# Kernel tuning notes

Measured on AMD Instinct MI355X. Metric: run time of the kernel, lower is better.

## Reference

```python
"""One inference step (DEPTH layers) of a hybrid chunk-causal streaming encoder.

Each layer: RMSNorm -> ONE combined input projection whose columns are split between
two parallel head groups (Hymba-style): (A) HGRN2 gated linear recurrence with state
expansion and learned per-layer forget lower bound, (B) differential attention (two
softmax maps, learned lambda, chunk-causal mask, no positional encoding). The head
groups' outputs are concatenated and go through ONE output projection, then a residual add,
RMSNorm -> squared-ReLU MLP -> residual add. One final RMSNorm.

Inputs:
  x_prompt   (BATCH, SEQ, D_MODEL)        first SEQ frames of BATCH new streams (pos 0..SEQ-1)
  x_sample   (DEC_BATCH, DEC_SEQ, D_MODEL) next frames of running streams (pos PAST_LEN..)
  cache_k    (DEPTH, DEC_BATCH, PAST_LEN, ATT_HEADS, 2*ATT_DH)  [K1|K2] rows of past frames
  cache_v    (DEPTH, DEC_BATCH, PAST_LEN, ATT_HEADS, ATT_DV)    V rows of past frames
  state_hgrn (DEPTH, DEC_BATCH, HG_HEADS, HG_DK, HG_DV)         HGRN2 recurrent matrix state
  + weights.
Outputs (tuple):
  y_prompt   (BATCH, SEQ, D_MODEL)
  y_sample   (DEC_BATCH, DEC_SEQ, D_MODEL)
  new_k_prompt (DEPTH, BATCH, SEQ, ATT_HEADS, 2*ATT_DH)
  new_v_prompt (DEPTH, BATCH, SEQ, ATT_HEADS, ATT_DV)
  new_state_prompt (DEPTH, BATCH, HG_HEADS, HG_DK, HG_DV)
  new_k_sample (DEPTH, DEC_BATCH, DEC_SEQ, ATT_HEADS, 2*ATT_DH)
  new_v_sample (DEPTH, DEC_BATCH, DEC_SEQ, ATT_HEADS, ATT_DV)
  new_state_sample (DEPTH, DEC_BATCH, HG_HEADS, HG_DK, HG_DV)
"""
import math
import jax, jax.numpy as jnp
from jax import lax

D_MODEL = 2048
BATCH = 1
SEQ = 8192
DEPTH = 1
DEC_BATCH = 8
DEC_SEQ = 64
PAST_LEN = 4096

CHUNK = 64
QBLOCK = 128
MIX_WIDTH = D_MODEL
HG_WIDTH = MIX_WIDTH // 2
ATT_WIDTH = MIX_WIDTH - HG_WIDTH
HG_EXPAND = 128
HG_HEADS = HG_WIDTH // HG_EXPAND
HG_DK = HG_EXPAND
HG_DV = HG_WIDTH // HG_HEADS
ATT_HEADS = 8
ATT_DV = ATT_WIDTH // ATT_HEADS
ATT_DH = ATT_DV // 2
D_FF = 4 * D_MODEL
IN_WIDTH = 4 * HG_WIDTH + 3 * ATT_WIDTH
EPS = 1e-6
NEG_INF = -1e30


def rmsnorm(x, gain, out_dtype):
    xf = x.astype(jnp.float32)
    y = xf * lax.rsqrt(jnp.mean(xf * xf, axis=-1, keepdims=True) + EPS)
    return (y * gain.astype(jnp.float32)).astype(out_dtype)


def lambda_init_fn(layer_idx):
    return 0.8 - 0.6 * math.exp(-0.3 * layer_idx)


def gla_chunkwise(q, k, v, logf, s0):
    """Per-token gated linear recurrence S_t = diag(f_t) S_{t-1} + k_t v_t^T, o_t = S_t^T q_t,
    evaluated chunk by chunk (exact per-token causality inside each chunk).
    q,k,logf: (B,L,H,DK); v: (B,L,H,DV); s0: (B,H,DK,DV). Returns o (B,L,H,DV), S_L."""
    B, L, H, DK = q.shape
    DV = v.shape[-1]
    n = -(-L // CHUNK)
    pad = n * CHUNK - L

    def prep(a):
        a = jnp.pad(a.astype(jnp.float32), ((0, 0), (0, pad), (0, 0), (0, 0)))
        return a.reshape(B, n, CHUNK, H, a.shape[-1]).transpose(1, 0, 2, 3, 4)

    qs, ks, vs, gs = prep(q), prep(k), prep(v), prep(logf)
    causal = jnp.tril(jnp.ones((CHUNK, CHUNK), dtype=bool))[None, :, :, None, None]

    def step(S, xs):
        qc, kc, vc, gc = xs
        b = jnp.cumsum(gc, axis=1)
        o_inter = jnp.einsum('bthk,bhkv->bthv', qc * jnp.exp(b), S)
        diff = b[:, :, None] - b[:, None, :]
        decay = jnp.where(causal, jnp.exp(jnp.minimum(diff, 0.0)), 0.0)
        A = jnp.einsum('bthk,bshk,btshk->bhts', qc, kc, decay)
        o_intra = jnp.einsum('bhts,bshv->bthv', A, vc)
        b_last = b[:, -1]
        k_dec = kc * jnp.exp(b_last[:, None] - b)
        S_new = jnp.exp(b_last)[..., None] * S + jnp.einsum('bshk,bshv->bhkv', k_dec, vc)
        return S_new, o_inter + o_intra

    S_fin, o = lax.scan(step, s0.astype(jnp.float32), (qs, ks, vs, gs))
    o = o.transpose(1, 0, 2, 3, 4).reshape(B, n * CHUNK, H, DV)[:, :L]
    return o, S_fin


def diff_attn_block(q, k, v, q_pos, k_pos, lam):
    """Differential attention with chunk-causal mask.
    q: (B,Q,H,2,DH), k: (B,K,H,2,DH), v: (B,K,H,DV). Returns (B,Q,H,DV) float32."""
    s = jnp.einsum('bqhcd,bkhcd->bhcqk', q.astype(jnp.float32), k.astype(jnp.float32)) * (ATT_DH ** -0.5)
    mask = (k_pos // CHUNK)[None, :] <= (q_pos // CHUNK)[:, None]
    s = jnp.where(mask, s, NEG_INF)
    p = jax.nn.softmax(s, axis=-1)
    w = p[:, :, 0] - lam * p[:, :, 1]
    return jnp.einsum('bhqk,bkhv->bqhv', w, v.astype(jnp.float32))


def trunk_layer(x, l, s0, past_k, past_v, norm_attn, w_in, lower_bounds, hg_norm,
                lambda_q1, lambda_k1, lambda_q2, lambda_k2, subln, w_out, norm_mlp, w_up, w_down):
    B, L, _ = x.shape
    dt = x.dtype
    h = rmsnorm(x, norm_attn[l], dt)
    p = h @ w_in[l]
    o0 = 0
    hq = p[..., o0:o0 + HG_WIDTH]; o0 += HG_WIDTH
    hf = p[..., o0:o0 + HG_WIDTH]; o0 += HG_WIDTH
    hi = p[..., o0:o0 + HG_WIDTH]; o0 += HG_WIDTH
    hg = p[..., o0:o0 + HG_WIDTH]; o0 += HG_WIDTH
    aq = p[..., o0:o0 + ATT_WIDTH]; o0 += ATT_WIDTH
    ak = p[..., o0:o0 + ATT_WIDTH]; o0 += ATT_WIDTH
    av = p[..., o0:o0 + ATT_WIDTH]

    lb = jnp.cumsum(jax.nn.softmax(lower_bounds.astype(jnp.float32), axis=0), axis=0)[l]
    f = lb + (1.0 - lb) * jax.nn.sigmoid(hf.astype(jnp.float32))
    logf = jnp.log(f)
    kg = 1.0 - f
    qg = jax.nn.silu(hq)
    heads_k = lambda a: a.reshape(B, L, HG_HEADS, HG_DK)
    o_hg, s_new = gla_chunkwise(heads_k(qg), heads_k(kg), hi.reshape(B, L, HG_HEADS, HG_DV),
                                heads_k(logf), s0)
    o_hg = rmsnorm(o_hg, hg_norm[l], jnp.float32) * jax.nn.silu(
        hg.reshape(B, L, HG_HEADS, HG_DV).astype(jnp.float32))

    lam_init = lambda_init_fn(l)
    lam = (jnp.exp(jnp.sum(lambda_q1[l].astype(jnp.float32) * lambda_k1[l].astype(jnp.float32)))
           - jnp.exp(jnp.sum(lambda_q2[l].astype(jnp.float32) * lambda_k2[l].astype(jnp.float32)))
           + lam_init)
    q5 = aq.reshape(B, L, ATT_HEADS, 2, ATT_DH)
    k5 = ak.reshape(B, L, ATT_HEADS, 2, ATT_DH)
    v4 = av.reshape(B, L, ATT_HEADS, ATT_DV)
    if past_k is None:
        k_pos = jnp.arange(L)

        def blk(i):
            qb = lax.dynamic_slice_in_dim(q5, i * QBLOCK, QBLOCK, axis=1)
            q_pos = i * QBLOCK + jnp.arange(QBLOCK)
            return diff_attn_block(qb, k5, v4, q_pos, k_pos, lam)

        o_at = lax.map(blk, jnp.arange(L // QBLOCK))
        o_at = o_at.transpose(1, 0, 2, 3, 4).reshape(B, L, ATT_HEADS, ATT_DV)
    else:
        P = past_k.shape[1]
        k_all = jnp.concatenate([past_k.reshape(B, P, ATT_HEADS, 2, ATT_DH).astype(k5.dtype), k5], axis=1)
        v_all = jnp.concatenate([past_v.astype(v4.dtype), v4], axis=1)
        q_pos = P + jnp.arange(L)
        k_pos = jnp.arange(P + L)
        o_at = diff_attn_block(q5, k_all, v_all, q_pos, k_pos, lam)
    o_at = rmsnorm(o_at, subln[l], jnp.float32) * (1.0 - lam_init)

    mix = jnp.concatenate([o_hg.reshape(B, L, HG_WIDTH), o_at.reshape(B, L, ATT_WIDTH)], axis=-1).astype(dt)
    x = x + mix @ w_out[l]
    hm = rmsnorm(x, norm_mlp[l], dt)
    x = x + jnp.square(jax.nn.relu(hm @ w_up[l])) @ w_down[l]
    return x, ak.reshape(B, L, ATT_HEADS, 2 * ATT_DH), v4, s_new


def setup_inputs(seed: int = 0) -> dict:
    key = jax.random.key(seed)
    ks = jax.random.split(key, 24)
    nrm = lambda k, shape, scale: jax.random.normal(k, shape, jnp.float32) * scale
    return {
        "x_prompt": nrm(ks[0], (BATCH, SEQ, D_MODEL), 1.0),
        "x_sample": nrm(ks[1], (DEC_BATCH, DEC_SEQ, D_MODEL), 1.0),
        "cache_k": nrm(ks[2], (DEPTH, DEC_BATCH, PAST_LEN, ATT_HEADS, 2 * ATT_DH), 1.0),
        "cache_v": nrm(ks[3], (DEPTH, DEC_BATCH, PAST_LEN, ATT_HEADS, ATT_DV), 1.0),
        "state_hgrn": nrm(ks[4], (DEPTH, DEC_BATCH, HG_HEADS, HG_DK, HG_DV), 0.1),
        "norm_attn": 1.0 + nrm(ks[5], (DEPTH, D_MODEL), 0.02),
        "w_in": nrm(ks[6], (DEPTH, D_MODEL, IN_WIDTH), D_MODEL ** -0.5),
        "lower_bounds": nrm(ks[7], (DEPTH + 1, HG_WIDTH), 0.1),
        "hg_norm": 1.0 + nrm(ks[8], (DEPTH, HG_DV), 0.02),
        "lambda_q1": nrm(ks[9], (DEPTH, ATT_DH), 0.1),
        "lambda_k1": nrm(ks[10], (DEPTH, ATT_DH), 0.1),
        "lambda_q2": nrm(ks[11], (DEPTH, ATT_DH), 0.1),
        "lambda_k2": nrm(ks[12], (DEPTH, ATT_DH), 0.1),
        "subln": 1.0 + nrm(ks[13], (DEPTH, ATT_DV), 0.02),
        "w_out": nrm(ks[14], (DEPTH, MIX_WIDTH, D_MODEL), MIX_WIDTH ** -0.5),
        "norm_mlp": 1.0 + nrm(ks[15], (DEPTH, D_MODEL), 0.02),
        "w_up": nrm(ks[16], (DEPTH, D_MODEL, D_FF), D_MODEL ** -0.5),
        "w_down": nrm(ks[17], (DEPTH, D_FF, D_MODEL), D_FF ** -0.5),
        "norm_final": 1.0 + nrm(ks[18], (D_MODEL,), 0.02),
    }


def reference(x_prompt, x_sample, cache_k, cache_v, state_hgrn, norm_attn, w_in, lower_bounds,
              hg_norm, lambda_q1, lambda_k1, lambda_q2, lambda_k2, subln, w_out, norm_mlp,
              w_up, w_down, norm_final):
    xp, xs = x_prompt, x_sample
    kp_list, vp_list, sp_list, ksl, vsl, ssl = [], [], [], [], [], []
    s0_prompt = jnp.zeros((xp.shape[0], HG_HEADS, HG_DK, HG_DV), jnp.float32)
    for l in range(DEPTH):
        xp, kp, vp, sp = trunk_layer(xp, l, s0_prompt, None, None, norm_attn, w_in, lower_bounds,
                                     hg_norm, lambda_q1, lambda_k1, lambda_q2, lambda_k2, subln,
                                     w_out, norm_mlp, w_up, w_down)
        xs, k_s, v_s, s_s = trunk_layer(xs, l, state_hgrn[l], cache_k[l], cache_v[l], norm_attn, w_in,
                                        lower_bounds, hg_norm, lambda_q1, lambda_k1, lambda_q2,
                                        lambda_k2, subln, w_out, norm_mlp, w_up, w_down)
        kp_list.append(kp); vp_list.append(vp); sp_list.append(sp)
        ksl.append(k_s); vsl.append(v_s); ssl.append(s_s)
    y_prompt = rmsnorm(xp, norm_final, xp.dtype)
    y_sample = rmsnorm(xs, norm_final, xs.dtype)
    new_k_prompt = jnp.stack(kp_list, axis=0)
    new_v_prompt = jnp.stack(vp_list, axis=0)
    new_state_prompt = jnp.stack(sp_list, axis=0)
    new_k_sample = jnp.stack(ksl, axis=0)
    new_v_sample = jnp.stack(vsl, axis=0)
    new_state_sample = jnp.stack(ssl, axis=0)
    return (y_prompt, y_sample, new_k_prompt, new_v_prompt, new_state_prompt,
            new_k_sample, new_v_sample, new_state_sample)
```

## Files before the change

kernel.hip:

```cpp
#include <hip/hip_runtime.h>
#include <hip/hip_cooperative_groups.h>
#include <cstdio>
#include <cstdint>
namespace cg = cooperative_groups;
namespace pg8 {
#define PG8_LAS __attribute__((address_space(3)))
typedef unsigned short bf16_t;
typedef short bf16x8 __attribute__((ext_vector_type(8)));
typedef float f32x4 __attribute__((ext_vector_type(4)));
typedef unsigned u32x4 __attribute__((ext_vector_type(4)));
constexpr int BM = 256, BK = 64, HALF = 128, HTB = HALF * BK * 2  , STAGE_BYTES = 8 * HTB, NXCD = 8, WGM = 8;

__host__ __device__ __forceinline__ int lds_byte(int r, int c) { const int st = (r >> 4) * 2 + (c >> 5), rr = r & 15, cc = c & 31, ob = rr * 64 + cc * 2; return st * 1024 + (ob ^ (((ob >> 9) & 1) << 5)); }
__host__ __device__ __forceinline__ void stage_rc(int b, int& R, int& C) { const int st = b / 1024, sb = b % 1024, swz = sb ^ (((sb >> 9) & 1) << 5); R = (st >> 1) * 16 + swz / 64; C = (st & 1) * 32 + (swz % 64) / 2; }
__host__ __device__ __forceinline__ int perm32(int rho) { const int n = rho >> 4, i = rho & 15; return 8 * (i >> 2) + 4 * n + (i & 3); }

struct Unit { int pm, pn, k0, nt, kind; };
struct Gemm { const bf16_t* A; const bf16_t* Bt; int M, N, K; };

struct StaticOrder {
    int nM, nN, nwg, G, c, ntk;
    __host__ __device__ void init(int M, int N, int G_, int c_, int ntk_) { nM = M / BM; nN = N / BM; nwg = nM * nN; G = G_; c = c_; ntk = ntk_; }
    __host__ __device__ bool next(int i, Unit& u) const {
        const long L = (long)i * G + c; if (L >= nwg) return false;
// ... 288 lines not shown
#pragma unroll
            for (int m = 0; m < 4; ++m) { const size_t row = rbase + ai * 128 + m * 16; float ss = 0.f;
#pragma unroll
                for (int bj = 0; bj < 2; ++bj)
#pragma unroll
                    for (int n = 0; n < 2; ++n) { const size_t off = row * DM + cbase + bj * 128 + n * 16;
                        const f32x4 v = acc[ai][bj][m][n] + *(const f32x4*)(xin + off);
                        ss += (v[0] * v[0] + v[1] * v[1]) + (v[2] * v[2] + v[3] * v[3]);
                        *(f32x4*)(X2 + off) = v; u32x2 w; w.x = pk2(v[0], v[1]); w.y = pk2(v[2], v[3]); *(u32x2*)(X2B + off) = w; }
                ss += __shfl_xor(ss, 16); ss += __shfl_xor(ss, 32);
                if (fq == 0) atomicAdd(SS + row, ss); }
    }
};
struct Epi3 {
    static constexpr bool PERM = false, AFTER_DRAIN = false;
    bf16* U; const float* SS; float* PART;
    __device__ __forceinline__ void operator()(const f32x4 (&acc)[2][2][4][2], const pg8::Unit& u, int wr, int wc, int fr, int fq) const {
        if (u.kind) { store_partial(acc, u, wr, wc, fr, fq, PART, FF); return; }
        const int cbase = u.pn * 256 + wc * 32 + fq * 4, rbase = u.pm * 256 + wr * 64 + fr;
#pragma unroll
        for (int ai = 0; ai < 2; ++ai)
#pragma unroll
            for (int m = 0; m < 4; ++m) { const size_t row = rbase + ai * 128 + m * 16;
                const float rstd = __builtin_amdgcn_rsqf(__hip_atomic_load(SS + row, __ATOMIC_RELAXED, __HIP_MEMORY_SCOPE_AGENT) * (1.f / DM) + EPS);
#pragma unroll
                for (int bj = 0; bj < 2; ++bj)
#pragma unroll
                    for (int n = 0; n < 2; ++n) { f32x4 v = acc[ai][bj][m][n] * rstd;
#pragma unroll
                        for (int j = 0; j < 4; ++j) { const float t = fmaxf(v[j], 0.f); v[j] = t * t; }
                        u32x2 w; w.x = pk2(v[0], v[1]); w.y = pk2(v[2], v[3]); *(u32x2*)(U + row * FF + cbase + bj * 128 + n * 16) = w; } }
    }
};
struct Epi4 {
    static constexpr bool PERM = false, AFTER_DRAIN = false;
    const float* X2; float* Y; float* PART;
    __device__ __forceinline__ void operator()(const f32x4 (&acc)[2][2][4][2], const pg8::Unit& u, int wr, int wc, int fr, int fq) const {
        if (u.kind) { store_partial(acc, u, wr, wc, fr, fq, PART, DM); return; }
        const int cbase = u.pn * 256 + wc * 32 + fq * 4, rbase = u.pm * 256 + wr * 64 + fr;
#pragma unroll
        for (int ai = 0; ai < 2; ++ai)
#pragma unroll
            for (int m = 0; m < 4; ++m) { const size_t row = rbase + ai * 128 + m * 16;
#pragma unroll
                for (int bj = 0; bj < 2; ++bj)
#pragma unroll
                    for (int n = 0; n < 2; ++n) { const size_t off = row * DM + cbase + bj * 128 + n * 16;
                        *(f32x4*)(Y + off) = acc[ai][bj][m][n] + *(const f32x4*)(X2 + off); } }
    }
};

__device__ __forceinline__ void p0_transpose_item(const float* W, int K, int N, bf16* WT, const float* gain, LAS float* scr, int item, int lane) {
    const int nblk = N / 32, kb = item / nblk, nb = item % nblk, k0 = 64 * kb, n0 = 32 * nb;
#pragma unroll 8
    for (int i = 0; i < 32; ++i) { const int kk = 2 * i + (lane >> 5); float v = W[(size_t)(k0 + kk) * N + n0 + (lane & 31)]; if (gain) v *= gain[k0 + kk]; scr[kk * 33 + (lane & 31)] = v; }
    asm volatile("s_waitcnt lgkmcnt(0)" ::: "memory");
    const int c = lane & 7;
#pragma unroll
    for (int j = 0; j < 4; ++j) { const int n = (lane >> 3) + 8 * j; const LAS float* s = scr + (8 * c) * 33 + n;
        u32x4 o; o.x = pk2(s[0 * 33], s[1 * 33]); o.y = pk2(s[2 * 33], s[3 * 33]); o.z = pk2(s[4 * 33], s[5 * 33]); o.w = pk2(s[6 * 33], s[7 * 33]);
        *(u32x4*)(WT + (size_t)(n0 + n) * K + k0 + 8 * c) = o; }
    asm volatile("s_waitcnt lgkmcnt(0)" ::: "memory");
}

constexpr int A_KP = 272, A_VP = 320, A_KB = 64 * A_KP, A_VB = 64 * A_VP, A_STG = A_KB + A_VB, A_XOFF = 2 * A_STG, A_XP = 132;
static_assert(A_XOFF + 128 * A_XP * 4 <= LDS_BYTES - 64, "attention LDS");
__device__ __forceinline__ void attn_step(const LAS unsigned char* sb, int kaddr, int vaddr, const bf16x8 (&qf)[4], f32x16 (&o)[4], float& m_run, float& l_run, bool& rebased) {
#define A_VLOAD(V, ks) do { _Pragma("unroll") for (int dt = 0; dt < 4; ++dt) { const LAS unsigned char* va_ = sb + vaddr + (16 * (ks)) * A_VP + dt * 64; V[dt] = tr2(va_, va_ + 8 * A_VP); } } while (0)
#define A_PV(V, P) do { _Pragma("unroll") for (int dt = 0; dt < 4; ++dt) o[dt] = MFMA32(V[dt], P, o[dt]); } while (0)
#define A_SB() __builtin_amdgcn_sched_barrier(0)
    bf16x8 k0[4], k1[4];
#pragma unroll
    for (int s = 0; s < 4; ++s) { k0[s] = *(const LAS bf16x8*)(sb + kaddr + 32 * s); k1[s] = *(const LAS bf16x8*)(sb + kaddr + 32 * A_KP + 32 * s); }
    A_SB();
    f32x16 s0, s1;
#pragma unroll
    for (int i = 0; i < 16; ++i) { s0[i] = 0.f; s1[i] = 0.f; }
#pragma unroll
    for (int s = 0; s < 4; ++s) { s0 = MFMA32(k0[s], qf[s], s0); s1 = MFMA32(k1[s], qf[s], s1); }
    bf16x8 va[4], vb[4];
    A_VLOAD(va, 0);
    A_SB();
    float mx = __builtin_fmaxf(s0[0], s1[0]);
#pragma unroll
    for (int i = 1; i < 16; ++i) mx = __builtin_fmaxf(mx, __builtin_fmaxf(s0[i], s1[i]));
    mx = __builtin_fmaxf(mx, __shfl_xor(mx, 32));
    if (rebased) {
#pragma unroll
        for (int i = 0; i < 16; ++i) { s0[i] -= m_run; s1[i] -= m_run; }
        mx -= m_run;
    }
    const bool need = (mx > 32.f) || (mx < -64.f);
    if (__any(need)) {
        const float d = need ? mx : 0.f, alpha = __builtin_amdgcn_exp2f(-d);
        m_run += d; l_run *= alpha;
#pragma unroll
        for (int i = 0; i < 16; ++i) { s0[i] -= d; s1[i] -= d; }
#pragma unroll
        for (int dt = 0; dt < 4; ++dt) o[dt] = o[dt] * alpha;
        rebased = true;
    }
    float ls = 0.f;
#pragma unroll
    for (int i = 0; i < 16; ++i) { s0[i] = __builtin_amdgcn_exp2f(s0[i]); s1[i] = __builtin_amdgcn_exp2f(s1[i]); ls += s0[i] + s1[i]; }
    l_run += ls;
    bf16x8 pf[4]; pf[0] = pack8(s0, 0); pf[1] = pack8(s0, 1); pf[2] = pack8(s1, 0); pf[3] = pack8(s1, 1);
    A_SB();
    A_VLOAD(vb, 1); A_SB(); A_PV(va, pf[0]); A_SB();
    A_VLOAD(va, 2); A_SB(); A_PV(vb, pf[1]); A_SB();
    A_VLOAD(vb, 3); A_SB(); A_PV(va, pf[2]); A_SB();
    A_PV(vb, pf[3]);
#undef A_VLOAD
#undef A_PV
#undef A_SB
}

__device__ __forceinline__ void attn_unit(LAS unsigned char* lds, const bf16* qp, const bf16* kp, const bf16* vp, int ntiles,
                                          bf16* op, float lam, const float* subln, int tid, int wave, int lane) {
    const int c = wave >> 2, qt = wave & 3, r = lane & 31, hh = lane >> 5;
    const int myt = ntiles - (qt < 2 ? 1 : 0);
    bf16x8 qf[4];
    { const bf16* q = qp + (size_t)(qt * 32 + r) * HW + c * 64 + 8 * hh;
#pragma unroll
      for (int s = 0; s < 4; ++s) qf[s] = *(const bf16x8*)(q + 16 * s); }
    const int key0 = tid >> 4, ch = tid & 15;
    const size_t g0 = (size_t)key0 * HW + ch * 8, g1 = g0 + (size_t)32 * HW;
    const int lk0 = key0 * A_KP + ch * 16, lk1 = lk0 + 32 * A_KP, lv0 = A_KB + key0 * A_VP + ch * 16, lv1 = lv0 + 32 * A_VP;
    u32x4 sa0, sa1, sa2, sa3, sb0, sb1, sb2, sb3;
#define A_GLOAD(S, t) do { const size_t tb = (size_t)(t) * 64 * HW; S##0 = *(const u32x4*)(kp + tb + g0); S##1 = *(const u32x4*)(kp + tb + g1); S##2 = *(const u32x4*)(vp + tb + g0); S##3 = *(const u32x4*)(vp + tb + g1); } while (0)
#define A_LSTORE(S, b) do { LAS unsigned char* sb_ = lds + (b) * A_STG; *(LAS u32x4*)(sb_ + lk0) = S##0; *(LAS u32x4*)(sb_ + lk1) = S##1; *(LAS u32x4*)(sb_ + lv0) = S##2; *(LAS u32x4*)(sb_ + lv1) = S##3; } while (0)
    f32x16 o[4];
#pragma unroll
    for (int dt = 0; dt < 4; ++dt)
#pragma unroll
        for (int i = 0; i < 16; ++i) o[dt][i] = 0.f;
    float m_run = 0.f, l_run = 0.f; bool rebased = false;
    const int kaddr = r * A_KP + c * 128 + 16 * hh;
    const int g16 = (lane >> 4) & 1, i16 = lane & 15, tq = i16 >> 2, tp = i16 & 3;
    const int vaddr = A_KB + (4 * hh + tq) * A_VP + (g16 * 16 + 4 * tp) * 2;
    A_GLOAD(sa, 0); A_GLOAD(sb, 1); A_LSTORE(sa, 0); __syncthreads();
    for (int t = 0; t < ntiles; t += 2) {
        if (t + 2 < ntiles) A_GLOAD(sa, t + 2);
        if (t < myt) attn_step(lds, kaddr, vaddr, qf, o, m_run, l_run, rebased);
        A_LSTORE(sb, 1);
        __syncthreads();
        if (t + 3 < ntiles) A_GLOAD(sb, t + 3);
        if (t + 1 < myt) attn_step(lds + A_STG, kaddr, vaddr, qf, o, m_run, l_run, rebased);
        if (t + 2 < ntiles) A_LSTORE(sa, 0);
        __syncthreads();
    }
#undef A_GLOAD
#undef A_LSTORE
    const float lt = l_run + __shfl_xor(l_run, 32);
    const float inv = 1.f / lt;
    LAS float* X = (LAS float*)(lds + A_XOFF);
    if (c == 1) {
#pragma unroll
        for (int dt = 0; dt < 4; ++dt)
#pragma unroll
            for (int g = 0; g < 4; ++g) { f32x4 v; v[0] = o[dt][4 * g] * inv; v[1] = o[dt][4 * g + 1] * inv; v[2] = o[dt][4 * g + 2] * inv; v[3] = o[dt][4 * g + 3] * inv;
                *(LAS f32x4*)(X + (qt * 32 + r) * A_XP + dt * 32 + 8 * g + 4 * hh) = v; }
    }
    __syncthreads();
    if (c == 0) {
        float ssq = 0.f;
#pragma unroll
        for (int dt = 0; dt < 4; ++dt)
#pragma unroll
            for (int g = 0; g < 4; ++g) { const f32x4 x2 = *(const LAS f32x4*)(X + (qt * 32 + r) * A_XP + dt * 32 + 8 * g + 4 * hh);
#pragma unroll
                for (int j = 0; j < 4; ++j) { const float v = o[dt][4 * g + j] * inv - lam * x2[j]; o[dt][4 * g + j] = v; ssq += v * v; } }
        ssq += __shfl_xor(ssq, 32);
        const float rms = __builtin_amdgcn_rsqf(ssq * (1.f / 128.f) + EPS) * (1.f - LAM_INIT);
        bf16* orow = op + (size_t)(qt * 32 + r) * DM;
#pragma unroll
        for (int dt = 0; dt < 4; ++dt)
#pragma unroll
            for (int g = 0; g < 4; ++g) { const int dv = dt * 32 + 8 * g + 4 * hh; const f32x4 w = *(const f32x4*)(subln + dv);
                u32x2 pw; pw.x = pk2(o[dt][4 * g] * rms * w[0], o[dt][4 * g + 1] * rms * w[1]); pw.y = pk2(o[dt][4 * g + 2] * rms * w[2], o[dt][4 * g + 3] * rms * w[3]);
                *(u32x2*)(orow + dv) = pw; }
    }
}

constexpr int AP_ROW = 132, AP_MAP = 64 * AP_ROW;
__device__ __forceinline__ void attn_unit_s(LAS unsigned char* lds, const bf16* qp, const float* ck, const float* cv, int t0, int nc, bool has_new, const float* kn, const float* vn,
                                            float* ap, int tid, int wave, int lane) {
    const int c = wave >> 2, qt = wave & 3, r = lane & 31, hh = lane >> 5;
    const int ntiles = nc + (has_new ? 1 : 0);
    if (qt < 2) {
        bf16x8 qf[4];
        { const bf16* q = qp + (size_t)(qt * 32 + r) * HW + c * 64 + 8 * hh;
#pragma unroll
          for (int s = 0; s < 4; ++s) qf[s] = *(const bf16x8*)(q + 16 * s); }
        f32x16 o[4];
#pragma unroll
        for (int dt = 0; dt < 4; ++dt)
#pragma unroll
            for (int i = 0; i < 16; ++i) o[dt][i] = 0.f;
        float m_run = 0.f, l_run = 0.f; bool rebased = false;
        const int kaddr = r * A_KP + c * 128 + 16 * hh;
        const int g16 = (lane >> 4) & 1, i16 = lane & 15, tq = i16 >> 2, tp = i16 & 3;
        const int vaddr = A_KB + (4 * hh + tq) * A_VP + (g16 * 16 + 4 * tp) * 2;
        __syncthreads();
        for (int t = 0; t < ntiles; ++t) {
            attn_step(lds + (t & 1) * A_STG, kaddr, vaddr, qf, o, m_run, l_run, rebased);
            __syncthreads();
        }
        const float lt = l_run + __shfl_xor(l_run, 32);
        float* row = ap + (size_t)c * AP_MAP + (size_t)(qt * 32 + r) * AP_ROW;
#pragma unroll
        for (int dt = 0; dt < 4; ++dt)
#pragma unroll
            for (int g = 0; g < 4; ++g) { f32x4 v; v[0] = o[dt][4 * g]; v[1] = o[dt][4 * g + 1]; v[2] = o[dt][4 * g + 2]; v[3] = o[dt][4 * g + 3];
                *(f32x4*)(row + dt * 32 + 8 * g + 4 * hh) = v; }
        if (hh == 0) { row[128] = m_run; row[129] = lt; }
    } else {
        const int lt = c * 128 + (qt & 1) * 64 + lane;
        const int key0 = lt >> 4, ch = lt & 15;
        const size_t g0 = (size_t)key0 * HW + ch * 8;
        const int lk = key0 * A_KP + ch * 16, lv = A_KB + key0 * A_VP + ch * 16;
        f32x4 fa[16], fb[16];
#define S_TILE(i, P) ((i) < nc ? (P == 0 ? ck : cv) + (size_t)(t0 + (i)) * 64 * HW : (P == 0 ? kn : vn))
#define S_LOAD(F, i) do { const float* kp_ = S_TILE(i, 0) + g0; const float* vp_ = S_TILE(i, 1) + g0; \
        _Pragma("unroll") for (int j = 0; j < 4; ++j) { F[2 * j] = *(const f32x4*)(kp_ + (size_t)j * 16 * HW); F[2 * j + 1] = *(const f32x4*)(kp_ + (size_t)j * 16 * HW + 4); \
                                                        F[8 + 2 * j] = *(const f32x4*)(vp_ + (size_t)j * 16 * HW); F[8 + 2 * j + 1] = *(const f32x4*)(vp_ + (size_t)j * 16 * HW + 4); } } while (0)
#define S_PK(a, b) ((u32x4){pk2((a)[0], (a)[1]), pk2((a)[2], (a)[3]), pk2((b)[0], (b)[1]), pk2((b)[2], (b)[3])})
#define S_STORE(F, b) do { LAS unsigned char* sb_ = lds + (b) * A_STG; \
        _Pragma("unroll") for (int j = 0; j < 4; ++j) { *(LAS u32x4*)(sb_ + lk + j * 16 * A_KP) = S_PK(F[2 * j], F[2 * j + 1]); *(LAS u32x4*)(sb_ + lv + j * 16 * A_VP) = S_PK(F[8 + 2 * j], F[8 + 2 * j + 1]); } } while (0)
        S_LOAD(fa, 0);
        if (ntiles > 1) S_LOAD(fb, 1);
        S_STORE(fa, 0);
        __syncthreads();
        for (int t = 0; t < ntiles; t += 2) {
            if (t + 2 < ntiles) S_LOAD(fa, t + 2);
            if (t + 1 < ntiles) S_STORE(fb, 1);
            __syncthreads();
            if (t + 1 >= ntiles) break;
            if (t + 3 < ntiles) S_LOAD(fb, t + 3);
            if (t + 2 < ntiles) S_STORE(fa, 0);
            __syncthreads();
        }
#undef S_TILE
#undef S_LOAD
#undef S_PK
#undef S_STORE
    }
}

__device__ __forceinline__ void gla1_item(LAS unsigned char* lds, int ci, int h, const bf16* VI, const float* LOGF, float* UT, float* DD, bf16* STB,
                                          const float* state_in, float* state_out, int tid, int wave, int lane) {
    const int m0 = ci * 64;
#pragma unroll
    for (int i = 0; i < 2; ++i) { const int id = tid + 512 * i, key = id >> 4, ch = id & 15;
        *(LAS u32x4*)(lds + key * A_VP + ch * 16) = *(const u32x4*)(VI + (size_t)(m0 + key) * HW + h * 128 + ch * 8); }
    const int ct = wave & 3, dh = wave >> 2, r = lane & 31, hh = lane >> 5, k = ct * 32 + r;
    float lf[64];
    { const float* p = LOGF + (size_t)m0 * HW + h * 128 + k;
#pragma unroll
      for (int t = 0; t < 64; ++t) lf[t] = p[(size_t)t * HW]; }
    float suf = 0.f;
#pragma unroll
    for (int tt = 0; tt < 64; ++tt) { const float l = lf[63 - tt]; lf[63 - tt] = (1.f - fexp(l)) * fexp(suf); suf += l; }
    const float d = fexp(suf);
    bf16x8 kf[4];
#pragma unroll
    for (int ks = 0; ks < 4; ++ks) { u32x4 p;
        const unsigned a0 = pk2(lf[16 * ks + 0], lf[16 * ks + 1]), a1 = pk2(lf[16 * ks + 2], lf[16 * ks + 3]), a2 = pk2(lf[16 * ks + 4], lf[16 * ks + 5]), a3 = pk2(lf[16 * ks + 6], lf[16 * ks + 7]);
        const unsigned b0 = pk2(lf[16 * ks + 8], lf[16 * ks + 9]), b1 = pk2(lf[16 * ks + 10], lf[16 * ks + 11]), b2 = pk2(lf[16 * ks + 12], lf[16 * ks + 13]), b3 = pk2(lf[16 * ks + 14], lf[16 * ks + 15]);
        p.x = hh ? b0 : a0; p.y = hh ? b1 : a1; p.z = hh ? b2 : a2; p.w = hh ? b3 : a3;
        kf[ks] = __builtin_bit_cast(bf16x8, p); }
    __syncthreads();
    const int g16 = (lane >> 4) & 1, i16 = lane & 15, tq = i16 >> 2, tp = i16 & 3;
    const int vaddr = (8 * hh + tq) * A_VP + (g16 * 16 + 4 * tp) * 2;
    f32x16 acc[2];
#pragma unroll
    for (int e = 0; e < 2; ++e)
#pragma unroll
        for (int i = 0; i < 16; ++i) acc[e][i] = 0.f;
#pragma unroll
    for (int ks = 0; ks < 4; ++ks)
#pragma unroll
        for (int e = 0; e < 2; ++e) { const LAS unsigned char* va = lds + vaddr + (16 * ks) * A_VP + (2 * dh + e) * 64;
            const bf16x8 vf = tr2(va, va + 4 * A_VP);
            acc[e] = MFMA32(vf, kf[ks], acc[e]); }
    if (ci < NCH_P) {
        float* ut = UT + (size_t)(ci * NH + h) * 16384;
#pragma unroll
        for (int e = 0; e < 2; ++e)
#pragma unroll
            for (int i = 0; i < 16; ++i) ut[((2 * dh + e) * 32 + crow(i, hh)) * 128 + k] = acc[e][i];
        if (dh == 0 && hh == 0) DD[(ci * NH + h) * 128 + k] = d;
    } else {
        const int b = ci - NCH_P; const size_t sb = ((size_t)(b * NH + h) * 128 + k) * 128;
// ... 125 lines not shown

__device__ __forceinline__ void xcd_barrier(const XcdBarrier& b) {
    asm volatile("s_waitcnt vmcnt(0)" ::: "memory");
    __syncthreads();
    if (threadIdx.x == 0) {
        unsigned* bar = b.bar;
        __builtin_amdgcn_s_waitcnt(0);
        unsigned nloc = b.st[0], nx = b.st[1];
        if (nloc == 0u) { xcd_barrier_complete(bar, b.x, nloc, nx); b.st[0] = nloc; b.st[1] = nx; }
        const unsigned old = xb_add(&bar[XB_XSUB(b.x)], 1u);
        const unsigned gen = old / nloc;
        if (old + 1u == (gen + 1u) * nloc) {
            __builtin_amdgcn_fence(__ATOMIC_RELEASE, "agent");
            asm volatile("s_waitcnt vmcnt(0)" ::: "memory");
            const unsigned og = xb_add(&bar[XB_TOP], 1u);
            const unsigned tg = og / nx;
            if (og + 1u == (tg + 1u) * nx) xb_add(&bar[XB_TOPGEN], 1u);
            else XB_SPIN(xb_ld(&bar[XB_TOPGEN]) == tg, bar);
            __builtin_amdgcn_fence(__ATOMIC_ACQUIRE, "agent");
            xb_add(&bar[XB_XGEN(b.x)], 1u);
            asm volatile("s_waitcnt vmcnt(0)" ::: "memory");
        } else {
            XB_SPIN(xb_ld(&bar[XB_XGEN(b.x)]) == gen, bar);
            __builtin_amdgcn_fence(__ATOMIC_ACQUIRE, "agent");
            asm volatile("s_waitcnt vmcnt(0)" ::: "memory");
        }
    }
    __syncthreads();
}

__global__ void __launch_bounds__(512, 2) hymba_fwd(Args a) {
    extern __shared__ __attribute__((aligned(16))) unsigned char lds_raw[];
    LAS unsigned char* lds = (LAS unsigned char*)lds_raw;
    cg::grid_group grid = cg::this_grid();
    if (threadIdx.x < 16) ((volatile LAS unsigned*)(lds + LDS_BYTES - 64))[threadIdx.x] = 0u;
    __syncthreads();
    const XcdBarrier xbar = xcd_barrier_post((unsigned*)(a.ws + WS_BAR), (volatile LAS unsigned*)(lds + LDS_BYTES - 64));
    const int tid = threadIdx.x, lane = tid & 63, wave = __builtin_amdgcn_readfirstlane(tid >> 6);
    const int G = gridDim.x, bid = blockIdx.x;
    unsigned char* ws = a.ws;
    const float *xp = a.in[0], *xs = a.in[1], *cache_k = a.in[2], *cache_v = a.in[3], *state_in = a.in[4], *norm_attn = a.in[5], *w_in = a.in[6], *lbw = a.in[7],
                *hgn = a.in[8], *lq1 = a.in[9], *lk1 = a.in[10], *lq2 = a.in[11], *lk2 = a.in[12], *subln = a.in[13], *w_out = a.in[14], *norm_mlp = a.in[15],
                *w_up = a.in[16], *w_down = a.in[17], *norm_final = a.in[18];
    float* out = a.out;
    float *SS2 = (float*)(ws + WS_SS2), *DD = (float*)(ws + WS_DD), *LOGF = (float*)(ws + WS_LOGF), *UT = (float*)(ws + WS_UT), *X2 = (float*)(ws + WS_X2);
    bf16 *WoutT = (bf16*)(ws + WS_WOUT), *WupT = (bf16*)(ws + WS_WUP), *WdownT = (bf16*)(ws + WS_WDOWN), *WinT = (bf16*)(ws + WS_WIN), *XN = (bf16*)(ws + WS_XN),
         *STB = (bf16*)(ws + WS_STB), *X2B = (bf16*)(ws + WS_X2B), *QG = (bf16*)(ws + WS_QG), *VI = (bf16*)(ws + WS_VI), *GG = (bf16*)(ws + WS_GG), *MIX = (bf16*)(ws + WS_MIX),
         *QB = (bf16*)(ws + WS_QB), *KB = (bf16*)(ws + WS_KB), *VB = (bf16*)(ws + WS_VB), *U = (bf16*)(ws + WS_U);
    float* AP = (float*)(ws + WS_AP);

    REP(0) {
        LAS float* scr = (LAS float*)(lds + wave * 16384);
        const int gw = bid * 8 + wave, NGW = G * 8;
        constexpr int I_IN = (DM / 64) * (INW / 32), I_OUT = (DM / 64) * (DM / 32), I_UP = (DM / 64) * (FF / 32), I_DN = (FF / 64) * (DM / 32);
        for (int it = gw; it < I_IN + I_OUT + I_UP + I_DN; it += NGW) {
            int r = it;
            if (r < I_IN) { p0_transpose_item(w_in, DM, INW, WinT, nullptr, scr, r, lane); continue; } r -= I_IN;
            if (r < I_OUT) { p0_transpose_item(w_out, DM, DM, WoutT, nullptr, scr, r, lane); continue; } r -= I_OUT;
            if (r < I_UP) { p0_transpose_item(w_up, DM, FF, WupT, norm_mlp, scr, r, lane); continue; } r -= I_UP;
            p0_transpose_item(w_down, FF, DM, WdownT, nullptr, scr, r, lane);
        }
        for (int m = gw; m < MT; m += NGW) {
            const f32x4* xr = (const f32x4*)(m < MP ? xp + (size_t)m * DM : xs + (size_t)(m - MP) * DM) + lane;
            f32x4 v[8]; float s = 0.f;
#pragma unroll
            for (int j = 0; j < 8; ++j) { v[j] = xr[64 * j]; s += (v[j][0] * v[j][0] + v[j][1] * v[j][1]) + (v[j][2] * v[j][2] + v[j][3] * v[j][3]); }
            const float rstd = __builtin_amdgcn_rsqf(wave_sum(s) * (1.f / DM) + EPS);
            u32x2* o8 = (u32x2*)(XN + (size_t)m * DM) + lane;
#pragma unroll
            for (int j = 0; j < 8; ++j) { const f32x4 g = ((const f32x4*)norm_attn)[lane + 64 * j]; u32x2 w;
                w.x = pk2(v[j][0] * rstd * g[0], v[j][1] * rstd * g[1]); w.y = pk2(v[j][2] * rstd * g[2], v[j][3] * rstd * g[3]); o8[64 * j] = w; }
        }
        for (int i = bid * 512 + tid; i < MT; i += G * 512) { SS2[i] = 0.f; }
    }
    grid.sync();

    REP(1) {
        pg8::Gemm g{XN, WinT, MT, INW, DM}; pg8::StaticOrder S; S.init(MT, INW, G, bid, DM / 64);
        Epi1 E{QG, VI, GG, QB, KB, VB, LOGF, out, lbw};
        pg8::gemm_phase<Epi1, pg8::StaticOrder, true, true>(lds, g, S, E);
    }
    xcd_barrier(xbar);

    {
        REP(2) for (int it = bid; it < NCH * NH; it += G) gla1_item(lds, it >> 3, it & 7, VI, LOGF, UT, DD, STB, state_in, out + O_SS, tid, wave, lane);
        const float sa = wave_sum(lq1[lane] * lk1[lane]), sb = wave_sum(lq2[lane] * lk2[lane]);
        const float lam = __expf(sa) - __expf(sb) + LAM_INIT;
        REP(3) { for (int pp = bid; pp < 256; pp += G) {
            const int h = pp >> 5, i = pp & 31, spos = pp % 3;
#pragma unroll 1
            for (int e = 0; e < 3; ++e) {
                int tid2 = tid; asm volatile("" : "+v"(tid2));
                const int lane2 = tid2 & 63;
                if (e == spos) {
                    const int su = pp >> 2, sq = pp & 3, b = su >> 3, hs = su & 7;
                    attn_unit_s(lds, QB + (size_t)(MP + b * 64) * HW + hs * 128, cache_k + ((size_t)b * PAST * NH + hs) * 128, cache_v + ((size_t)b * PAST * NH + hs) * 128,
                                16 * sq, 16, sq == 3, out + O_KS + (size_t)(b * 64) * HW + hs * 128, out + O_VS + (size_t)(b * 64) * HW + hs * 128,
                                AP + (size_t)pp * 2 * AP_MAP, tid2, wave, lane2);
                }
                if (e < 2) { const int qb = e ? 63 - i : i;
                    attn_unit(lds, QB + (size_t)(qb * 128) * HW + h * 128, KB + h * 128, VB + h * 128, 2 * (qb + 1),
                              MIX + (size_t)(qb * 128) * DM + HW + h * 128, lam, subln, tid2, wave, lane2); }
            }
        } }
    }
    xcd_barrier(xbar);

    REP(4) for (int gid = bid * 512 + tid; gid < NH * 16384; gid += G * 512) {
        const int h = gid >> 14, e = gid & 16383, k = e & 127, dv = e >> 7;
        float run = 0.f;
        for (int c0 = 0; c0 < NCH_P; c0 += 8) {
            float u[8], dd[8];
#pragma unroll
            for (int j = 0; j < 8; ++j) { u[j] = UT[(size_t)((c0 + j) * NH + h) * 16384 + e]; dd[j] = DD[((c0 + j) * NH + h) * 128 + k]; }
#pragma unroll
            for (int j = 0; j < 8; ++j) { STB[(size_t)((c0 + j) * NH + h) * 16384 + e] = (bf16)(pk2(run, 0.f) & 0xffffu); run = dd[j] * run + u[j]; }
        }
        out[O_SP + (size_t)(h * 128 + k) * 128 + dv] = run;
    }
    xcd_barrier(xbar);

    REP(5) for (int it = bid; it < NCH * NH; it += G) gla3_item(lds, it >> 3, it & 7, QG, VI, GG, LOGF, STB, hgn, MIX, tid, wave, lane);
    {
        const float sa = wave_sum(lq1[lane] * lk1[lane]), sb = wave_sum(lq2[lane] * lk2[lane]);
        const float lam = __expf(sa) - __expf(sb) + LAM_INIT;
        for (int rw = bid * 8 + wave; rw < 64 * 64; rw += G * 8) {
            const int su = rw >> 6, row = rw & 63, b = su >> 3, hs = su & 7;
            float oc[2][2];
#pragma unroll
            for (int c = 0; c < 2; ++c) {
                const float* p0 = AP + ((size_t)(su * 4) * 2 + c) * AP_MAP + (size_t)row * AP_ROW;
                float m[4], l[4]; float M = -3.0e38f;
#pragma unroll
                for (int q = 0; q < 4; ++q) { m[q] = p0[(size_t)q * 2 * AP_MAP + 128]; l[q] = p0[(size_t)q * 2 * AP_MAP + 129]; M = fmaxf(M, m[q]); }
                float L = 0.f, a0 = 0.f, a1 = 0.f;
#pragma unroll
                for (int q = 0; q < 4; ++q) { const float w = __builtin_amdgcn_exp2f(m[q] - M); L += w * l[q];
                    const float2 v = *(const float2*)(p0 + (size_t)q * 2 * AP_MAP + 2 * lane); a0 += w * v.x; a1 += w * v.y; }
                const float inv = 1.f / L; oc[c][0] = a0 * inv; oc[c][1] = a1 * inv;
            }
            const float v0 = oc[0][0] - lam * oc[1][0], v1 = oc[0][1] - lam * oc[1][1];
            const float ssq = wave_sum(v0 * v0 + v1 * v1);
            const float rms = __builtin_amdgcn_rsqf(ssq * (1.f / 128.f) + EPS) * (1.f - LAM_INIT);
            *(unsigned*)(MIX + (size_t)(MP + b * 64 + row) * DM + HW + hs * 128 + 2 * lane) = pk2(v0 * rms * subln[2 * lane], v1 * rms * subln[2 * lane + 1]);
        }
    }
    xcd_barrier(xbar);

    float* PART = (float*)(ws + WS_PART);
    {
        pg8::Gemm g{MIX, WoutT, MT, DM, DM}; SplitOrder S; S.init(MP, DM, G, bid, DM / 64, 16);
        Epi2 E{xp, xs, X2, X2B, SS2, PART};
        pg8::gemm_phase<Epi2, SplitOrder, true, true>(lds, g, S, E);
    }
    xcd_barrier(xbar);
    for (int r = wave * G + bid; r < MS; r += 8 * G) {
        const size_t m = (size_t)MP + r; float ss = 0.f;
#pragma unroll
        for (int j = 0; j < 8; ++j) { const int cix = (lane + 64 * j) * 4; f32x4 v = *(const f32x4*)(xs + (size_t)r * DM + cix);
#pragma unroll
            for (int p = 0; p < 16; ++p) v = v + *(const f32x4*)(PART + ((size_t)p * MS + r) * DM + cix);
            ss += (v[0] * v[0] + v[1] * v[1]) + (v[2] * v[2] + v[3] * v[3]);
            *(f32x4*)(X2 + m * DM + cix) = v; u32x2 w; w.x = pk2(v[0], v[1]); w.y = pk2(v[2], v[3]); *(u32x2*)(X2B + m * DM + cix) = w; }
        ss = wave_sum(ss);
        if (lane == 0) SS2[m] = ss;
    }
    xcd_barrier(xbar);

    REP(6) {
        pg8::Gemm g{X2B, WupT, MT, FF, DM}; SplitOrder S; S.init(MP, FF, G, bid, DM / 64, 4);
        Epi3 E{U, SS2, PART};
        pg8::gemm_phase<Epi3, SplitOrder, true, true>(lds, g, S, E);
    }
    xcd_barrier(xbar);
    for (int r = wave * G + bid; r < MS; r += 8 * G) {
        const size_t m = (size_t)MP + r;
        const float rstd = __builtin_amdgcn_rsqf(SS2[m] * (1.f / DM) + EPS);
#pragma unroll 4
        for (int j = 0; j < 32; ++j) { const int cix = (lane + 64 * j) * 4; f32x4 v = *(const f32x4*)(PART + (size_t)r * FF + cix);
#pragma unroll
            for (int p = 1; p < 4; ++p) v = v + *(const f32x4*)(PART + ((size_t)p * MS + r) * FF + cix);
#pragma unroll
            for (int q = 0; q < 4; ++q) { const float t = fmaxf(v[q] * rstd, 0.f); v[q] = t * t; }
            u32x2 w; w.x = pk2(v[0], v[1]); w.y = pk2(v[2], v[3]); *(u32x2*)(U + m * FF + cix) = w; }
    }
    xcd_barrier(xbar);

    {
        pg8::Gemm g{U, WdownT, MT, DM, FF}; SplitOrder S; S.init(MP, DM, G, bid, FF / 64, 16);
        Epi4 E{X2, out + O_Y, PART};
        pg8::gemm_phase<Epi4, SplitOrder, true, true>(lds, g, S, E);
    }
    xcd_barrier(xbar);

    {
        const int gw = bid * 8 + wave, NGW = G * 8;
        for (int m = gw; m < MT; m += NGW) {
            f32x4* yr = (f32x4*)(out + O_Y + (size_t)m * DM) + lane;
            f32x4 v[8]; float ss = 0.f;
            if (m < MP) {
#pragma unroll
                for (int j = 0; j < 8; ++j) v[j] = yr[64 * j];
            } else {
                const int r = m - MP;
#pragma unroll
                for (int j = 0; j < 8; ++j) { const int cix = (lane + 64 * j) * 4; v[j] = *(const f32x4*)(X2 + (size_t)m * DM + cix);
#pragma unroll
                    for (int p = 0; p < 16; ++p) v[j] = v[j] + *(const f32x4*)(PART + ((size_t)p * MS + r) * DM + cix); }
            }
#pragma unroll
            for (int j = 0; j < 8; ++j) ss += (v[j][0] * v[j][0] + v[j][1] * v[j][1]) + (v[j][2] * v[j][2] + v[j][3] * v[j][3]);
            const float rstd = __builtin_amdgcn_rsqf(wave_sum(ss) * (1.f / DM) + EPS);
#pragma unroll
            for (int j = 0; j < 8; ++j) { const f32x4 g = ((const f32x4*)norm_final)[lane + 64 * j]; yr[64 * j] = v[j] * rstd * g; }
        }
    }
}

extern "C" void kernel_launch(void* const* d_in, const int* in_sizes, int n_in, void* d_out, int out_size, void* d_ws, size_t ws_size, hipStream_t stream) {
    static int grid = 0;
    if (grid == 0) {
        if (n_in != 19 || ws_size < WS_END) { fprintf(stderr, "kernel_launch: expected 19 inputs and >= %zu bytes of workspace; got %d, %zu\n", (size_t)WS_END, n_in, ws_size); grid = -1; return; }
        int dev = 0, cus = 0, per_cu = 0;
        hipGetDevice(&dev);
        hipDeviceGetAttribute(&cus, hipDeviceAttributeMultiprocessorCount, dev);
        if (hipFuncSetAttribute((const void*)hymba_fwd, hipFuncAttributeMaxDynamicSharedMemorySize, LDS_BYTES) != hipSuccess) { fprintf(stderr, "kernel_launch: hipFuncSetAttribute failed\n"); grid = -1; return; }
        if (hipOccupancyMaxActiveBlocksPerMultiprocessor(&per_cu, (const void*)hymba_fwd, 512, LDS_BYTES) != hipSuccess || per_cu < 1) { fprintf(stderr, "kernel_launch: occupancy query failed (%d)\n", per_cu); grid = -1; return; }
        grid = cus * (per_cu > 1 ? 1 : per_cu);
    }
    if (grid < 0) return;
    if (hipMemsetAsync((char*)d_ws + WS_BAR, 0, WS_BAR_BYTES, stream) != hipSuccess) { fprintf(stderr, "kernel_launch: memset failed\n"); return; }
    Args a{};
    for (int i = 0; i < 19; ++i) a.in[i] = (const float*)d_in[i];
    a.out = (float*)d_out; a.ws = (unsigned char*)d_ws;
    void* args[] = {&a};
    hipError_t e = hipLaunchCooperativeKernel((const void*)hymba_fwd, dim3(grid), dim3(512), args, LDS_BYTES, stream);
    if (e != hipSuccess) fprintf(stderr, "cooperative launch failed: %s (grid %d)\n", hipGetErrorString(e), grid);
}
```

Baseline: 1.550 ms.

## Defer weight transposes into GEMM tail, dynamic XCD-local attention scheduling, lighter barriers

Only the w_in transpose now runs before the input-projection GEMM. The w_out/w_up/w_down transposes move to after that GEMM, on the blocks left idle by its partial last wave. Attention work items are now taken from per-head atomic counters that prefer the block's own XCD, replacing the static stride. __syncthreads in the attention loops becomes a raw LDS waitcnt plus s_barrier, and the transpose load is vectorised to f32x4. New REP profiling wrappers are also added. The deferred transposes could delay the phase barrier, and the atomic counters need to be reset between calls.

```diff
diff --git a/kernel.hip b/kernel.hip
--- a/kernel.hip
+++ b/kernel.hip
@@ -364,17 +364,26 @@
 
 __device__ __forceinline__ void p0_transpose_item(const float* W, int K, int N, bf16* WT, const float* gain, LAS float* scr, int item, int lane) {
     const int nblk = N / 32, kb = item / nblk, nb = item % nblk, k0 = 64 * kb, n0 = 32 * nb;
-#pragma unroll 8
-    for (int i = 0; i < 32; ++i) { const int kk = 2 * i + (lane >> 5); float v = W[(size_t)(k0 + kk) * N + n0 + (lane & 31)]; if (gain) v *= gain[k0 + kk]; scr[kk * 33 + (lane & 31)] = v; }
+    const int kk = lane >> 3, n4 = (lane & 7) * 4;
+    f32x4 v[8];
+#pragma unroll
+    for (int j = 0; j < 8; ++j) v[j] = *(const f32x4*)(W + (size_t)(k0 + 8 * j + kk) * N + n0 + n4);
+    if (gain) {
+#pragma unroll
+        for (int j = 0; j < 8; ++j) v[j] = v[j] * gain[k0 + 8 * j + kk];
+    }
+#pragma unroll
+    for (int j = 0; j < 8; ++j) { LAS float* d = scr + (8 * j + kk) * 33 + n4; d[0] = v[j][0]; d[1] = v[j][1]; d[2] = v[j][2]; d[3] = v[j][3]; }
     asm volatile("s_waitcnt lgkmcnt(0)" ::: "memory");
     const int c = lane & 7;
 #pragma unroll
-    for (int j = 0; j < 4; ++j) { const int n = (lane >> 3) + 8 * j; const LAS float* s = scr + (8 * c) * 33 + n;
-        u32x4 o; o.x = pk2(s[0 * 33], s[1 * 33]); o.y = pk2(s[2 * 33], s[3 * 33]); o.z = pk2(s[4 * 33], s[5 * 33]); o.w = pk2(s[6 * 33], s[7 * 33]);
+    for (int j = 0; j < 4; ++j) { const int n = (lane >> 3) + 8 * j; const LAS float* sp = scr + (8 * c) * 33 + n;
+        u32x4 o; o.x = pk2(sp[0 * 33], sp[1 * 33]); o.y = pk2(sp[2 * 33], sp[3 * 33]); o.z = pk2(sp[4 * 33], sp[5 * 33]); o.w = pk2(sp[6 * 33], sp[7 * 33]);
         *(u32x4*)(WT + (size_t)(n0 + n) * K + k0 + 8 * c) = o; }
     asm volatile("s_waitcnt lgkmcnt(0)" ::: "memory");
 }
 
+#define LBAR() do { asm volatile("s_waitcnt lgkmcnt(0)" ::: "memory"); __builtin_amdgcn_s_barrier(); asm volatile("" ::: "memory"); } while (0)
 constexpr int A_KP = 272, A_VP = 320, A_KB = 64 * A_KP, A_VB = 64 * A_VP, A_STG = A_KB + A_VB, A_XOFF = 2 * A_STG, A_XP = 132;
 static_assert(A_XOFF + 128 * A_XP * 4 <= LDS_BYTES - 64, "attention LDS");
 __device__ __forceinline__ void attn_step(const LAS unsigned char* sb, int kaddr, int vaddr, const bf16x8 (&qf)[4], f32x16 (&o)[4], float& m_run, float& l_run, bool& rebased) {
@@ -450,16 +459,16 @@
     const int kaddr = r * A_KP + c * 128 + 16 * hh;
     const int g16 = (lane >> 4) & 1, i16 = lane & 15, tq = i16 >> 2, tp = i16 & 3;
     const int vaddr = A_KB + (4 * hh + tq) * A_VP + (g16 * 16 + 4 * tp) * 2;
-    A_GLOAD(sa, 0); A_GLOAD(sb, 1); A_LSTORE(sa, 0); __syncthreads();
+    A_GLOAD(sa, 0); A_GLOAD(sb, 1); A_LSTORE(sa, 0); LBAR();
     for (int t = 0; t < ntiles; t += 2) {
         if (t + 2 < ntiles) A_GLOAD(sa, t + 2);
         if (t < myt) attn_step(lds, kaddr, vaddr, qf, o, m_run, l_run, rebased);
         A_LSTORE(sb, 1);
-        __syncthreads();
+        LBAR();
         if (t + 3 < ntiles) A_GLOAD(sb, t + 3);
         if (t + 1 < myt) attn_step(lds + A_STG, kaddr, vaddr, qf, o, m_run, l_run, rebased);
         if (t + 2 < ntiles) A_LSTORE(sa, 0);
-        __syncthreads();
+        LBAR();
     }
 #undef A_GLOAD
 #undef A_LSTORE
@@ -473,7 +482,7 @@
             for (int g = 0; g < 4; ++g) { f32x4 v; v[0] = o[dt][4 * g] * inv; v[1] = o[dt][4 * g + 1] * inv; v[2] = o[dt][4 * g + 2] * inv; v[3] = o[dt][4 * g + 3] * inv;
                 *(LAS f32x4*)(X + (qt * 32 + r) * A_XP + dt * 32 + 8 * g + 4 * hh) = v; }
     }
-    __syncthreads();
+    LBAR();
     if (c == 0) {
         float ssq = 0.f;
 #pragma unroll
@@ -513,10 +522,10 @@
         const int kaddr = r * A_KP + c * 128 + 16 * hh;
         const int g16 = (lane >> 4) & 1, i16 = lane & 15, tq = i16 >> 2, tp = i16 & 3;
         const int vaddr = A_KB + (4 * hh + tq) * A_VP + (g16 * 16 + 4 * tp) * 2;
-        __syncthreads();
+        LBAR();
         for (int t = 0; t < ntiles; ++t) {
             attn_step(lds + (t & 1) * A_STG, kaddr, vaddr, qf, o, m_run, l_run, rebased);
-            __syncthreads();
+            LBAR();
         }
         const float lt = l_run + __shfl_xor(l_run, 32);
         float* row = ap + (size_t)c * AP_MAP + (size_t)(qt * 32 + r) * AP_ROW;
@@ -542,15 +551,15 @@
         S_LOAD(fa, 0);
         if (ntiles > 1) S_LOAD(fb, 1);
         S_STORE(fa, 0);
-        __syncthreads();
+        LBAR();
         for (int t = 0; t < ntiles; t += 2) {
             if (t + 2 < ntiles) S_LOAD(fa, t + 2);
             if (t + 1 < ntiles) S_STORE(fb, 1);
-            __syncthreads();
+            LBAR();
             if (t + 1 >= ntiles) break;
             if (t + 3 < ntiles) S_LOAD(fb, t + 3);
             if (t + 2 < ntiles) S_STORE(fa, 0);
-            __syncthreads();
+            LBAR();
         }
 #undef S_TILE
 #undef S_LOAD
@@ -782,14 +791,8 @@
     REP(0) {
         LAS float* scr = (LAS float*)(lds + wave * 16384);
         const int gw = bid * 8 + wave, NGW = G * 8;
-        constexpr int I_IN = (DM / 64) * (INW / 32), I_OUT = (DM / 64) * (DM / 32), I_UP = (DM / 64) * (FF / 32), I_DN = (FF / 64) * (DM / 32);
-        for (int it = gw; it < I_IN + I_OUT + I_UP + I_DN; it += NGW) {
-            int r = it;
-            if (r < I_IN) { p0_transpose_item(w_in, DM, INW, WinT, nullptr, scr, r, lane); continue; } r -= I_IN;
-            if (r < I_OUT) { p0_transpose_item(w_out, DM, DM, WoutT, nullptr, scr, r, lane); continue; } r -= I_OUT;
-            if (r < I_UP) { p0_transpose_item(w_up, DM, FF, WupT, norm_mlp, scr, r, lane); continue; } r -= I_UP;
-            p0_transpose_item(w_down, FF, DM, WdownT, nullptr, scr, r, lane);
-        }
+        constexpr int I_IN = (DM / 64) * (INW / 32);
+        for (int it = gw; it < I_IN; it += NGW) p0_transpose_item(w_in, DM, INW, WinT, nullptr, scr, it, lane);
         for (int m = gw; m < MT; m += NGW) {
             const f32x4* xr = (const f32x4*)(m < MP ? xp + (size_t)m * DM : xs + (size_t)(m - MP) * DM) + lane;
             f32x4 v[8]; float s = 0.f;
@@ -809,6 +812,17 @@
         pg8::Gemm g{XN, WinT, MT, INW, DM}; pg8::StaticOrder S; S.init(MT, INW, G, bid, DM / 64);
         Epi1 E{QG, VI, GG, QB, KB, VB, LOGF, out, lbw};
         pg8::gemm_phase<Epi1, pg8::StaticOrder, true, true>(lds, g, S, E);
+        const int rem = S.nwg % G, nshort = rem ? G - rem : G, sidx = rem ? bid - rem : bid;
+        if (sidx >= 0) {
+            constexpr int I_OUT = (DM / 64) * (DM / 32), I_UP = (DM / 64) * (FF / 32), I_DN = (FF / 64) * (DM / 32);
+            LAS float* scr = (LAS float*)(lds + wave * 16384);
+            for (int it = sidx * 8 + wave; it < I_OUT + I_UP + I_DN; it += nshort * 8) {
+                int r = it;
+                if (r < I_OUT) { p0_transpose_item(w_out, DM, DM, WoutT, nullptr, scr, r, lane); continue; } r -= I_OUT;
+                if (r < I_UP) { p0_transpose_item(w_up, DM, FF, WupT, norm_mlp, scr, r, lane); continue; } r -= I_UP;
+                p0_transpose_item(w_down, FF, DM, WdownT, nullptr, scr, r, lane);
+            }
+        }
     }
     xcd_barrier(xbar);
 
@@ -816,20 +830,29 @@
         REP(2) for (int it = bid; it < NCH * NH; it += G) gla1_item(lds, it >> 3, it & 7, VI, LOGF, UT, DD, STB, state_in, out + O_SS, tid, wave, lane);
         const float sa = wave_sum(lq1[lane] * lk1[lane]), sb = wave_sum(lq2[lane] * lk2[lane]);
         const float lam = __expf(sa) - __expf(sb) + LAM_INIT;
-        REP(3) { for (int pp = bid; pp < 256; pp += G) {
-            const int h = pp >> 5, i = pp & 31, spos = pp % 3;
+        { for (int rnd = 0; rnd * G < 256; ++rnd) {
+            if (tid == 0) {
+                unsigned* cnt = (unsigned*)(ws + WS_BAR) + 3520; int got = -1;
+                for (int k = 0; k < 8 && got < 0; ++k) { const int hq = (int)((xbar.x + k) & 7u); const unsigned sl = atomicAdd(cnt + 64 * hq, 1u); if (sl < 32u) got = hq * 32 + (int)sl; }
+                *(volatile LAS int*)(lds + LDS_BYTES - 32) = got;
+            }
+            __syncthreads();
+            const int pp = __builtin_amdgcn_readfirstlane(*(volatile LAS int*)(lds + LDS_BYTES - 32));
+            __syncthreads();
+            if (pp < 0) continue;
+            const int h = pp >> 5, i = pp & 31, spos = i % 3;
 #pragma unroll 1
             for (int e = 0; e < 3; ++e) {
                 int tid2 = tid; asm volatile("" : "+v"(tid2));
                 const int lane2 = tid2 & 63;
                 if (e == spos) {
                     const int su = pp >> 2, sq = pp & 3, b = su >> 3, hs = su & 7;
-                    attn_unit_s(lds, QB + (size_t)(MP + b * 64) * HW + hs * 128, cache_k + ((size_t)b * PAST * NH + hs) * 128, cache_v + ((size_t)b * PAST * NH + hs) * 128,
+                    REP(8) attn_unit_s(lds, QB + (size_t)(MP + b * 64) * HW + hs * 128, cache_k + ((size_t)b * PAST * NH + hs) * 128, cache_v + ((size_t)b * PAST * NH + hs) * 128,
                                 16 * sq, 16, sq == 3, out + O_KS + (size_t)(b * 64) * HW + hs * 128, out + O_VS + (size_t)(b * 64) * HW + hs * 128,
                                 AP + (size_t)pp * 2 * AP_MAP, tid2, wave, lane2);
                 }
                 if (e < 2) { const int qb = e ? 63 - i : i;
-                    attn_unit(lds, QB + (size_t)(qb * 128) * HW + h * 128, KB + h * 128, VB + h * 128, 2 * (qb + 1),
+                    REP(3) attn_unit(lds, QB + (size_t)(qb * 128) * HW + h * 128, KB + h * 128, VB + h * 128, 2 * (qb + 1),
                               MIX + (size_t)(qb * 128) * DM + HW + h * 128, lam, subln, tid2, wave, lane2); }
             }
         } }
@@ -916,7 +939,7 @@
     }
     xcd_barrier(xbar);
 
-    {
+    REP(9) {
         pg8::Gemm g{U, WdownT, MT, DM, FF}; SplitOrder S; S.init(MP, DM, G, bid, FF / 64, 16);
         Epi4 E{X2, out + O_Y, PART};
         pg8::gemm_phase<Epi4, SplitOrder, true, true>(lds, g, S, E);
```

After: 1.447 ms. 6.7% less time.
